# Performance work log

Hardware: AMD Instinct MI355X
Metric: run time of the kernel (lower is better)

Reference implementation:

```python
"""Two layers of a hybrid decoder trunk with parallel gated token mixers.

Input  x: (BATCH, SEQ, D_MODEL) float32 residual stream.
Output  : (BATCH, SEQ, D_MODEL) after DEPTH layers and a final RMSNorm.

16 learned meta tokens are prepended before layer 0 and dropped at the end.
The working sequence is [112 masked pad | 16 meta | SEQ real]. The meta tokens
thus form their own leading partial chunk and real frames keep their
128-aligned chunk boundaries.

Each layer has three sub-layers:
  h += 1/2 * SwiGLU_1(RMSNorm(h))                      (macaron first half)
  h += Mixer(RMSNorm(h))                               (parallel gated mixers)
  h += 1/2 * SwiGLU_2(RMSNorm(h))                      (macaron second half)

Mixer(u):
  One combined projection u @ w_in is partitioned into
  [ret q | ret k | ret v | ret gate | sb q | sb k | sb v | gate A | gate B].
  Branch A is multi-scale retention, computed chunkwise-recurrently. It uses
  rotary q/k, GroupNorm and a swish gate, then a projection to D_MODEL.
  Branch B is stick-breaking attention. It has no positional encoding and is
  strictly causal; it is computed over 128-query blocks and then projected
  to D_MODEL.
  The merge is y = sigmoid(gA) * yA + sigmoid(gB) * yB, followed by y @ w_out.
"""
import jax, jax.numpy as jnp
from jax import lax
import numpy as np

D_MODEL = 1024
BATCH = 4
SEQ = 4096
DEPTH = 2

N_META = 16
CHUNK = 128
RET_HEADS = 8
RET_DK = D_MODEL // (2 * RET_HEADS)
RET_DV = 2 * RET_DK
SB_HEADS = 8
SB_DH = D_MODEL // (2 * SB_HEADS)
D_FF = ((8 * D_MODEL // 3 + 255) // 256) * 256
ROPE_BASE = 10000.0
EPS = 1e-6

COL_SIZES = [RET_HEADS * RET_DK, RET_HEADS * RET_DK, RET_HEADS * RET_DV, RET_HEADS * RET_DV,
             SB_HEADS * SB_DH, SB_HEADS * SB_DH, SB_HEADS * SB_DH, D_MODEL, D_MODEL]
D_IN = int(sum(COL_SIZES))
SPLITS = [int(s) for s in np.cumsum(COL_SIZES)[:-1]]


def rmsnorm(x, g):
    xf = x.astype(jnp.float32)
    r = lax.rsqrt(jnp.mean(xf * xf, axis=-1, keepdims=True) + EPS)
    return (xf * r).astype(x.dtype) * g


def swiglu(x, w_gu, w_down):
    a, b = jnp.split(x @ w_gu, 2, axis=-1)
    return (jax.nn.silu(a) * b) @ w_down


def rotary(t, pos):
    dh = t.shape[-1]
    freqs = ROPE_BASE ** (-jnp.arange(0, dh, 2, dtype=jnp.float32) / dh)
    ang = pos[:, None] * freqs[None, :]
    cos, sin = jnp.cos(ang), jnp.sin(ang)
    tf = t.astype(jnp.float32)
    t1, t2 = tf[..., : dh // 2], tf[..., dh // 2:]
    return jnp.concatenate([t1 * cos - t2 * sin, t1 * sin + t2 * cos], axis=-1).astype(t.dtype)


def retention(q, k, v, valid):
    """Chunkwise-recurrent multi-scale retention.
    q, k: (B, H, L, dk); v: (B, H, L, dv); valid: (L,) bool. Returns (B, H, L, dv) float32."""
    B, H, L, dk = q.shape
    dv = v.shape[-1]
    N = L // CHUNK
    log_gamma = jnp.log(1.0 - 2.0 ** (-5.0 - jnp.arange(H, dtype=jnp.float32)))
    vmask = valid.astype(jnp.float32)[None, None, :, None]
    qf = q.astype(jnp.float32).reshape(B, H, N, CHUNK, dk)
    kf = (k.astype(jnp.float32) * vmask * dk ** -0.5).reshape(B, H, N, CHUNK, dk)
    vf = (v.astype(jnp.float32) * vmask).reshape(B, H, N, CHUNK, dv)
    idx = jnp.arange(CHUNK, dtype=jnp.float32)
    diff = idx[:, None] - idx[None, :]
    decay = jnp.where(diff >= 0, jnp.exp(log_gamma[:, None, None] * jnp.maximum(diff, 0.0)), 0.0)
    scores = jnp.einsum('bhncd,bhnsd->bhncs', qf, kf) * decay[None, :, None]
    o_intra = jnp.einsum('bhncs,bhnse->bhnce', scores, vf)
    k_decay = jnp.exp(log_gamma[:, None] * (CHUNK - 1 - idx)[None, :])
    kv = jnp.einsum('bhnsd,bhnse->bhnde', kf * k_decay[None, :, None, :, None], vf)
    chunk_decay = jnp.exp(log_gamma * CHUNK)[None, :, None, None]

    def step(R, kv_n):
        return R * chunk_decay + kv_n, R

    _, R_prev = lax.scan(step, jnp.zeros((B, H, dk, dv), jnp.float32), jnp.moveaxis(kv, 2, 0))
    R_prev = jnp.moveaxis(R_prev, 0, 2)
    q_decay = jnp.exp(log_gamma[:, None] * (idx + 1.0)[None, :])
    o_cross = jnp.einsum('bhncd,bhnde->bhnce', qf, R_prev) * q_decay[None, :, None, :, None]
    return (o_intra + o_cross).reshape(B, H, L, dv)


def stick_breaking(q, k, v, valid):
    """Strictly causal stick-breaking attention over 128-query blocks.
    A[t,s] = sigmoid(z_ts) * prod_{s<j<t} (1 - sigmoid(z_tj)), computed in log space.
    q, k, v: (B, H, L, dh); valid: (L,) bool. Returns (B, H, L, dh) float32."""
    B, H, L, dh = q.shape
    NB = L // CHUNK
    kf = k.astype(jnp.float32)
    vf = v.astype(jnp.float32)
    qb = jnp.moveaxis(q.astype(jnp.float32).reshape(B, H, NB, CHUNK, dh), 2, 0)
    kpos = jnp.arange(L)
    scale = dh ** -0.5

    def block(args):
        q_blk, n = args
        qpos = n * CHUNK + jnp.arange(CHUNK)
        z = jnp.einsum('bhqd,bhkd->bhqk', q_blk, kf) * scale
        mask = ((kpos[None, :] < qpos[:, None]) & valid[None, :])[None, None]
        log_1mb = jnp.where(mask, jax.nn.log_sigmoid(-z), 0.0)
        acc = lax.cumsum(log_1mb, axis=3, reverse=True) - log_1mb
        a = jnp.where(mask, jnp.exp(jax.nn.log_sigmoid(z) + acc), 0.0)
        return jnp.einsum('bhqk,bhkd->bhqd', a, vf)

    o = lax.map(block, (qb, jnp.arange(NB)))
    return jnp.moveaxis(o, 0, 2).reshape(B, H, L, dh)


def mixer(u, w_in, ret_gn, w_ret_proj, w_sb_proj, w_out, pos, valid):
    B, L, _ = u.shape
    rq, rk, rv, rg, sq, sk, sv, ga, gb = jnp.split(u @ w_in, SPLITS, axis=-1)

    def heads(t, n):
        return t.reshape(B, L, n, -1).transpose(0, 2, 1, 3)

    o_r = retention(rotary(heads(rq, RET_HEADS), pos), rotary(heads(rk, RET_HEADS), pos),
                    heads(rv, RET_HEADS), valid)
    mu = jnp.mean(o_r, axis=-1, keepdims=True)
    var = jnp.mean(jnp.square(o_r - mu), axis=-1, keepdims=True)
    o_r = ((o_r - mu) * lax.rsqrt(var + EPS)).transpose(0, 2, 1, 3).reshape(B, L, RET_HEADS * RET_DV)
    y_ret = (jax.nn.silu(rg) * (o_r.astype(u.dtype) * ret_gn)) @ w_ret_proj
    o_s = stick_breaking(heads(sq, SB_HEADS), heads(sk, SB_HEADS), heads(sv, SB_HEADS), valid)
    y_sb = o_s.transpose(0, 2, 1, 3).reshape(B, L, SB_HEADS * SB_DH).astype(u.dtype) @ w_sb_proj
    return (jax.nn.sigmoid(ga) * y_ret + jax.nn.sigmoid(gb) * y_sb) @ w_out


def setup_inputs(seed: int = 0) -> dict:
    key = jax.random.key(seed)
    ks = jax.random.split(key, 20)
    f32 = jnp.float32

    def w(k, shape, fan_in):
        return jax.random.normal(k, shape, f32) * fan_in ** -0.5

    def gain(k, shape):
        return 1.0 + 0.01 * jax.random.normal(k, shape, f32)

    return {
        "x": jax.random.normal(ks[0], (BATCH, SEQ, D_MODEL), f32),
        "meta": jax.random.normal(ks[1], (N_META, D_MODEL), f32),
        "ffn1_norm": gain(ks[2], (DEPTH, D_MODEL)),
        "ffn1_w_gu": w(ks[3], (DEPTH, D_MODEL, 2 * D_FF), D_MODEL),
        "ffn1_w_down": w(ks[4], (DEPTH, D_FF, D_MODEL), D_FF),
        "mix_norm": gain(ks[5], (DEPTH, D_MODEL)),
        "w_in": w(ks[6], (DEPTH, D_MODEL, D_IN), D_MODEL),
        "ret_gn": gain(ks[7], (DEPTH, RET_HEADS * RET_DV)),
        "w_ret_proj": w(ks[8], (DEPTH, RET_HEADS * RET_DV, D_MODEL), RET_HEADS * RET_DV),
        "w_sb_proj": w(ks[9], (DEPTH, SB_HEADS * SB_DH, D_MODEL), SB_HEADS * SB_DH),
        "w_out": w(ks[10], (DEPTH, D_MODEL, D_MODEL), D_MODEL),
        "ffn2_norm": gain(ks[11], (DEPTH, D_MODEL)),
        "ffn2_w_gu": w(ks[12], (DEPTH, D_MODEL, 2 * D_FF), D_MODEL),
        "ffn2_w_down": w(ks[13], (DEPTH, D_FF, D_MODEL), D_FF),
        "final_norm": gain(ks[14], (D_MODEL,)),
    }


def reference(x, meta, ffn1_norm, ffn1_w_gu, ffn1_w_down, mix_norm, w_in, ret_gn,
              w_ret_proj, w_sb_proj, w_out, ffn2_norm, ffn2_w_gu, ffn2_w_down, final_norm):
    B, S, D = x.shape
    pad = CHUNK - N_META
    h = jnp.concatenate([jnp.zeros((B, pad, D), x.dtype),
                         jnp.broadcast_to(meta.astype(x.dtype)[None], (B, N_META, D)), x], axis=1)
    L = S + CHUNK
    idx = jnp.arange(L)
    valid = idx >= pad
    pos = (idx - pad).astype(jnp.float32)
    for l in range(DEPTH):
        h = h + 0.5 * swiglu(rmsnorm(h, ffn1_norm[l]), ffn1_w_gu[l], ffn1_w_down[l])
        h = h + mixer(rmsnorm(h, mix_norm[l]), w_in[l], ret_gn[l], w_ret_proj[l],
                      w_sb_proj[l], w_out[l], pos, valid)
        h = h + 0.5 * swiglu(rmsnorm(h, ffn2_norm[l]), ffn2_w_gu[l], ffn2_w_down[l])
    h = rmsnorm(h, final_norm)
    return h[:, CHUNK:]
```

## Files before the change

### kernel.hip

```cpp
#include <hip/hip_runtime.h>
#include <hip/hip_cooperative_groups.h>
#include <cstdio>
#include <cstdint>
namespace cg = cooperative_groups;

constexpr int DM = 1024, NBATCH = 4, SEQ = 4096, LSEQ = 4224, DFF = 2816, DIN = 6656;
constexpr int MR = NBATCH * SEQ;
constexpr int MX = NBATCH * 128;
constexpr int M = MR + MX;
constexpr float EPS = 1e-6f;
constexpr float LOG2E = 1.4426950408889634f;
constexpr float SBC2 = 0.125f * LOG2E;

constexpr size_t MiB = 1u << 20;
constexpr size_t WS_CTL = 0, CTL_ZERO_BYTES = 1 * MiB;
constexpr size_t WS_TAB = 1 * MiB;
constexpr size_t WS_SS = 3 * MiB;
constexpr size_t WS_HSIDE = 4 * MiB;
constexpr size_t WS_W = 6 * MiB;
constexpr size_t W_GU1 = 0, W_DN1 = W_GU1 + (size_t)2 * DFF * DM * 2, W_IN = W_DN1 + (size_t)DM * DFF * 2, W_RET = W_IN + (size_t)DIN * DM * 2,
                 W_SB = W_RET + (size_t)DM * DM * 2, W_OUT = W_SB + (size_t)DM * 512 * 2, W_GU2 = W_OUT + (size_t)DM * DM * 2, W_DN2 = W_GU2 + (size_t)2 * DFF * DM * 2,
                 W_END = W_DN2 + (size_t)DM * DFF * 2;
static_assert(W_END <= 52 * MiB, "weights");
constexpr size_t WS_HB = 58 * MiB;
// ... 523 lines not shown
        for (int dt = 0; dt < 2; ++dt)
#pragma unroll
            for (int g = 0; g < 4; ++g) { u32x2 w; w.x = cvtpk(o[dt][4 * g], o[dt][4 * g + 1]); w.y = cvtpk(o[dt][4 * g + 2], o[dt][4 * g + 3]); *(u32x2*)(op + 32 * dt + 8 * g) = w; } }
    __syncthreads();
}
}
namespace retk {
typedef short bf16x8 __attribute__((ext_vector_type(8)));
typedef float f32x16 __attribute__((ext_vector_type(16)));
typedef float f32x4 __attribute__((ext_vector_type(4)));
typedef float f32x2 __attribute__((ext_vector_type(2)));
typedef unsigned u32x2 __attribute__((ext_vector_type(2)));
typedef unsigned u32x4 __attribute__((ext_vector_type(4)));
constexpr int KSTR = 144, TSTR = 272;
constexpr int K_OFF = 0, KDT_OFF = 128 * KSTR, VT_OFF = KDT_OFF + 64 * TSTR, RT_OFF = VT_OFF + 128 * TSTR, GN_OFF = RT_OFF + 128 * KSTR, LDS_END = GN_OFF + 2048;
static_assert(LDS_END <= 131072, "retention LDS");
using sbk::cvtpk;
__device__ __forceinline__ int crow(int i, int hi) { return (i & 3) + 8 * (i >> 2) + 4 * hi; }
__device__ __forceinline__ float loggamma2(int h) { return __builtin_amdgcn_logf(1.0f - __builtin_amdgcn_exp2f(-5.0f - (float)h)); }
__device__ __forceinline__ void scatter_t(LAS unsigned char* base, int ch, int ls, const u32x4& v) {
    LAS unsigned short* d = (LAS unsigned short*)(base + (8 * ch) * TSTR + ls * 2); const unsigned* w = (const unsigned*)&v;
#pragma unroll
    for (int e = 0; e < 4; ++e) { d[(2 * e) * (TSTR / 2)] = (unsigned short)(w[e] & 0xffffu); d[(2 * e + 1) * (TSTR / 2)] = (unsigned short)(w[e] >> 16); }
}

__device__ __forceinline__ void kv_item(unsigned char* ws, LAS unsigned char* lds, int b, int h, int n, int tid) {
    const int lane = tid & 63, wave = __builtin_amdgcn_readfirstlane(tid >> 6), r = lane & 31, hi = lane >> 5, et = wave >> 1, dtl = wave & 1;
    const unsigned short* RK = (const unsigned short*)(ws + WS_RK); const unsigned short* RV = (const unsigned short*)(ws + WS_RV);
    const int ls = tid & 127, lc = tid >> 7; const int rowbase = n > 0 ? b * 4096 + 128 * (n - 1) : MR - 112;
    const float lg = loggamma2(h), kdec = __builtin_amdgcn_exp2f((float)(127 - ls) * lg);
    u32x4 kreg[2], vreg[4];
    const bool kvalid = n > 0 || ls >= 112;
#pragma unroll
    for (int i = 0; i < 2; ++i) kreg[i] = kvalid ? *(const u32x4*)(RK + (size_t)(rowbase + ls) * 512 + 64 * h + 8 * (lc + 4 * i)) : (u32x4){0u, 0u, 0u, 0u};
#pragma unroll
    for (int i = 0; i < 4; ++i) vreg[i] = kvalid ? *(const u32x4*)(RV + (size_t)(rowbase + ls) * 1024 + 128 * h + 8 * (lc + 4 * i)) : (u32x4){0u, 0u, 0u, 0u};
#pragma unroll
    for (int i = 0; i < 2; ++i) { const unsigned* kw = (const unsigned*)&kreg[i]; u32x4 kd;  unsigned* kdp = (unsigned*)&kd;
#pragma unroll
        for (int e = 0; e < 4; ++e) kdp[e] = cvtpk(__builtin_bit_cast(float, kw[e] << 16) * kdec, __builtin_bit_cast(float, kw[e] & 0xffff0000u) * kdec);
        scatter_t(lds + KDT_OFF, lc + 4 * i, ls, kd); }
#pragma unroll
    for (int i = 0; i < 4; ++i) scatter_t(lds + VT_OFF, lc + 4 * i, ls, vreg[i]);
    __syncthreads();
    f32x16 rs;
#pragma unroll
    for (int i = 0; i < 16; ++i) rs[i] = 0.f;
    { LAS const unsigned char* ap = lds + VT_OFF + (32 * et + r) * TSTR + hi * 16; LAS const unsigned char* bp = lds + KDT_OFF + (32 * dtl + r) * TSTR + hi * 16;
#pragma unroll
      for (int ks = 0; ks < 8; ++ks) rs = __builtin_amdgcn_mfma_f32_32x32x16_bf16(*(LAS const bf16x8*)(ap + 32 * ks), *(LAS const bf16x8*)(bp + 32 * ks), rs, 0, 0, 0); }
    u32x4 o0, o1; unsigned* p0 = (unsigned*)&o0; unsigned* p1 = (unsigned*)&o1;
#pragma unroll
    for (int e = 0; e < 4; ++e) { p0[e] = cvtpk(rs[2 * e], rs[2 * e + 1]); p1[e] = cvtpk(rs[8 + 2 * e], rs[8 + 2 * e + 1]); }
    u32x4* dst = (u32x4*)(ws + WS_KV + ((size_t)((b * 8 + h) * 33 + n) * 8 + wave) * 2048) + 2 * lane;
    dst[0] = o0; dst[1] = o1;
    __syncthreads();
}

__device__ __forceinline__ void out_item(unsigned char* ws, const float* ret_gn, LAS unsigned char* lds, int b, int h, int n, int tid) {
    const int lane = tid & 63, wave = __builtin_amdgcn_readfirstlane(tid >> 6), r = lane & 31, hi = lane >> 5;
    const int rb = wave & 3, dh = wave >> 2, et = wave >> 1, dtl = wave & 1;
    const unsigned short* RQ = (const unsigned short*)(ws + WS_RQ); const unsigned short* RK = (const unsigned short*)(ws + WS_RK); const unsigned short* RV = (const unsigned short*)(ws + WS_RV);
    unsigned short* RG = (unsigned short*)(ws + WS_RG);
    const float lg = loggamma2(h);
    const float cd = __builtin_amdgcn_exp2f(128.0f * lg), qdec = __builtin_amdgcn_exp2f((float)(32 * rb + r + 1) * lg);
    const int ls = tid & 127, lc = tid >> 7; const int rowbase = n > 0 ? b * 4096 + 128 * (n - 1) : MR - 112;
    u32x4 kreg[2], vreg[4]; bf16x8 qf[4];
    const bool kvalid = n > 0 || ls >= 112;
#pragma unroll
    for (int i = 0; i < 2; ++i) kreg[i] = kvalid ? *(const u32x4*)(RK + (size_t)(rowbase + ls) * 512 + 64 * h + 8 * (lc + 4 * i)) : (u32x4){0u, 0u, 0u, 0u};
#pragma unroll
    for (int i = 0; i < 4; ++i) vreg[i] = kvalid ? *(const u32x4*)(RV + (size_t)(rowbase + ls) * 1024 + 128 * h + 8 * (lc + 4 * i)) : (u32x4){0u, 0u, 0u, 0u};
    const bool qvalid = n > 0 || (32 * rb + r) >= 112;
#pragma unroll
    for (int s = 0; s < 4; ++s) qf[s] = qvalid ? *(const bf16x8*)(RQ + (size_t)(rowbase + 32 * rb + r) * 512 + 64 * h + 16 * s + 8 * hi) : (bf16x8){0, 0, 0, 0, 0, 0, 0, 0};
    unsigned short* gp = RG + (size_t)(rowbase + 32 * rb + r) * 1024 + 128 * h + 64 * dh + 4 * hi; const float* gnp = ret_gn + 128 * h + 64 * dh + 4 * hi;
    u32x2 rgv[8];
#pragma unroll
    for (int j = 0; j < 8; ++j) rgv[j] = qvalid ? *(const u32x2*)(gp + 32 * (j >> 2) + 8 * (j & 3)) : (u32x2){0u, 0u};
    f32x16 rs;
#pragma unroll
    for (int i = 0; i < 16; ++i) rs[i] = 0.f;
    { const u32x4* src = (const u32x4*)(ws + WS_KV + ((size_t)((b * 8 + h) * 33) * 8 + wave) * 2048) + 2 * lane;
#pragma unroll 8
      for (int m = 0; m < n; ++m) { const u32x4 a0 = src[(size_t)m * 1024], a1 = src[(size_t)m * 1024 + 1]; const unsigned* q0 = (const unsigned*)&a0; const unsigned* q1 = (const unsigned*)&a1;
#pragma unroll
          for (int e = 0; e < 4; ++e) { rs[2 * e] = rs[2 * e] * cd + __builtin_bit_cast(float, q0[e] << 16); rs[2 * e + 1] = rs[2 * e + 1] * cd + __builtin_bit_cast(float, q0[e] & 0xffff0000u);
              rs[8 + 2 * e] = rs[8 + 2 * e] * cd + __builtin_bit_cast(float, q1[e] << 16); rs[8 + 2 * e + 1] = rs[8 + 2 * e + 1] * cd + __builtin_bit_cast(float, q1[e] & 0xffff0000u); } } }
#pragma unroll
    for (int i = 0; i < 2; ++i) *(LAS u32x4*)(lds + K_OFF + ls * KSTR + (lc + 4 * i) * 16) = kreg[i];
#pragma unroll
    for (int i = 0; i < 4; ++i) scatter_t(lds + VT_OFF, lc + 4 * i, ls, vreg[i]);
#pragma unroll
    for (int i = 0; i < 16; i += 2) { const unsigned w = cvtpk(rs[i], rs[i + 1]);
        *(LAS unsigned short*)(lds + RT_OFF + (32 * et + crow(i, hi)) * KSTR + (32 * dtl + r) * 2) = (unsigned short)(w & 0xffffu);
        *(LAS unsigned short*)(lds + RT_OFF + (32 * et + crow(i + 1, hi)) * KSTR + (32 * dtl + r) * 2) = (unsigned short)(w >> 16); }
    __syncthreads();
    f32x16 o[2];
#pragma unroll
    for (int i = 0; i < 16; ++i) { o[0][i] = 0.f; o[1][i] = 0.f; }
#pragma unroll 1
    for (int sb = 0; sb <= rb; ++sb) {
        f32x16 p;
#pragma unroll
        for (int i = 0; i < 16; ++i) p[i] = 0.f;
        LAS const unsigned char* kp = lds + K_OFF + (32 * sb + r) * KSTR + hi * 16;
#pragma unroll
        for (int s = 0; s < 4; ++s) p = __builtin_amdgcn_mfma_f32_32x32x16_bf16(*(LAS const bf16x8*)(kp + 32 * s), qf[s], p, 0, 0, 0);
        unsigned pw[8]; const int dl0 = 32 * (rb - sb) + r;
#pragma unroll
        for (int i = 0; i < 16; i += 2) { const int d0 = dl0 - crow(i, hi), d1 = d0 - 1;
            const float a0 = d0 >= 0 ? p[i] * __builtin_amdgcn_exp2f((float)d0 * lg) : 0.f, a1 = d1 >= 0 ? p[i + 1] * __builtin_amdgcn_exp2f((float)d1 * lg) : 0.f;
            pw[i >> 1] = cvtpk(a0, a1); }
        const u32x4 pb0 = {pw[0], pw[1], pw[2], pw[3]}, pb1 = {pw[4], pw[5], pw[6], pw[7]};
#pragma unroll
        for (int e2 = 0; e2 < 2; ++e2) {
            LAS const unsigned char* vp = lds + VT_OFF + (32 * (2 * dh + e2) + r) * TSTR + (32 * sb + 4 * hi) * 2;
            const u32x2 a0 = *(LAS const u32x2*)(vp), a1 = *(LAS const u32x2*)(vp + 16), b0 = *(LAS const u32x2*)(vp + 32), b1 = *(LAS const u32x2*)(vp + 48);
            const u32x4 v0 = {a0.x, a0.y, a1.x, a1.y}, v1 = {b0.x, b0.y, b1.x, b1.y};
            o[e2] = __builtin_amdgcn_mfma_f32_32x32x16_bf16(__builtin_bit_cast(bf16x8, v0), __builtin_bit_cast(bf16x8, pb0), o[e2], 0, 0, 0);
            o[e2] = __builtin_amdgcn_mfma_f32_32x32x16_bf16(__builtin_bit_cast(bf16x8, v1), __builtin_bit_cast(bf16x8, pb1), o[e2], 0, 0, 0);
        }
    }
    if (n > 0) {
#pragma unroll
        for (int e2 = 0; e2 < 2; ++e2) { f32x16 x;
#pragma unroll
            for (int i = 0; i < 16; ++i) x[i] = 0.f;
            LAS const unsigned char* rp = lds + RT_OFF + (32 * (2 * dh + e2) + r) * KSTR + hi * 16;
#pragma unroll
            for (int s = 0; s < 4; ++s) x = __builtin_amdgcn_mfma_f32_32x32x16_bf16(*(LAS const bf16x8*)(rp + 32 * s), qf[s], x, 0, 0, 0);
#pragma unroll
            for (int i = 0; i < 16; ++i) o[e2][i] += x[i] * qdec; }
    }
    float s1 = 0.f, s2 = 0.f;
#pragma unroll
    for (int i = 0; i < 16; ++i) { s1 += o[0][i] + o[1][i]; s2 += o[0][i] * o[0][i] + o[1][i] * o[1][i]; }
    s1 += __shfl_xor(s1, 32); s2 += __shfl_xor(s2, 32);
    LAS f32x2* gnx = (LAS f32x2*)(lds + GN_OFF);
    if (hi == 0) gnx[dh * 128 + 32 * rb + r] = (f32x2){s1, s2};
    __syncthreads();
    { const f32x2 ot = gnx[(dh ^ 1) * 128 + 32 * rb + r]; s1 += ot.x; s2 += ot.y; }
    const float mu = s1 * (1.0f / 128.0f); const float rstd = __builtin_amdgcn_rsqf(fmaxf(s2 * (1.0f / 128.0f) - mu * mu, 0.f) + EPS);
#pragma unroll
    for (int e2 = 0; e2 < 2; ++e2)
#pragma unroll
        for (int g = 0; g < 4; ++g) { const f32x4 gv = *(const f32x4*)(gnp + 32 * e2 + 8 * g); const u32x2 rg = rgv[4 * e2 + g];
            const float y0 = (o[e2][4 * g] - mu) * rstd * gv[0] * __builtin_bit_cast(float, rg.x << 16), y1 = (o[e2][4 * g + 1] - mu) * rstd * gv[1] * __builtin_bit_cast(float, rg.x & 0xffff0000u);
            const float y2 = (o[e2][4 * g + 2] - mu) * rstd * gv[2] * __builtin_bit_cast(float, rg.y << 16), y3 = (o[e2][4 * g + 3] - mu) * rstd * gv[3] * __builtin_bit_cast(float, rg.y & 0xffff0000u);
            u32x2 w; w.x = cvtpk(y0, y1); w.y = cvtpk(y2, y3); if (qvalid) *(u32x2*)(gp + 32 * e2 + 8 * g) = w; }
    __syncthreads();
}

constexpr int N_SB = 512, N_KV = 32 * 33, N_ITEMS1 = N_SB + N_KV + 8, N_ITEMS2 = 32 * 32 + 8;
template <int PHASE> __device__ __forceinline__ void mixer_phase(unsigned char* ws, const float* ret_gn, LAS unsigned char* lds, volatile LAS unsigned* slot, unsigned* ctr, int tid_in) {
    int tid = tid_in; asm volatile("" : "+v"(tid));
    for (;;) {
        __syncthreads();
        if (tid == 0) slot[0] = __hip_atomic_fetch_add(ctr, 1u, __ATOMIC_RELAXED, __HIP_MEMORY_SCOPE_AGENT);
        __syncthreads();
        const int idx = (int)slot[0];
        if (PHASE == 1) {
            if (idx >= N_ITEMS1) break;
            if (idx < N_SB) { const int j = 15 - (idx >> 5), bh = idx & 31; sbk::sb_unit(ws, lds, bh >> 3, bh & 7, 128 + 256 * j, 256, tid); }
            else if (idx < N_SB + N_KV) { const int q = idx - N_SB, bh = q / 33, n = q - 33 * bh; kv_item(ws, lds, bh >> 3, bh & 7, n, tid); }
            else { const int hh = idx - N_SB - N_KV; sbk::sb_unit(ws, lds, 0, hh, 0, 128, tid); }
        } else {
            if (idx >= N_ITEMS2) break;
            if (idx < 1024) { const int n = 32 - idx / 32, bh = idx & 31; out_item(ws, ret_gn, lds, bh >> 3, bh & 7, n, tid); }
            else out_item(ws, ret_gn, lds, 0, idx - 1024, 0, tid);
        }
    }
}
}
namespace mini {
typedef short bf16x8 __attribute__((ext_vector_type(8)));
typedef float f32x4 __attribute__((ext_vector_type(4)));
typedef unsigned u32x2 __attribute__((ext_vector_type(2)));
using pg8::cvt_pk_bf16; using pg8::ss_t; using pg8::rowscale; using pg8::fsigmoid; using pg8::bflo; using pg8::bfhi;
template <int K> __device__ __forceinline__ f32x4 part(const unsigned short* A, const unsigned short* B, int wave, int lane) {
    constexpr int nks = K >> 8;
    const int rr = lane & 15, kg = lane >> 4;
    const unsigned short* ap = A + (size_t)rr * K + 32 * nks * wave + 8 * kg; const unsigned short* bp = B + (size_t)rr * K + 32 * nks * wave + 8 * kg;
    bf16x8 av[nks], bv[nks];
#pragma unroll
    for (int ks = 0; ks < nks; ++ks) { av[ks] = *(const bf16x8*)(ap + 32 * ks); bv[ks] = *(const bf16x8*)(bp + 32 * ks); }
    f32x4 acc = {0.f, 0.f, 0.f, 0.f};
#pragma unroll
    for (int ks = 0; ks < nks; ++ks) acc = __builtin_amdgcn_mfma_f32_16x16x32_bf16(bv[ks], av[ks], acc, 0, 0, 0);
    return acc;
}
template <bool TWO, int K0, int K1> __device__ __forceinline__ void task(LAS unsigned char* lds, const unsigned short* A0, const unsigned short* B0, const unsigned short* A1, const unsigned short* B1,
                                                          f32x4& r0, f32x4& r1, int wave, int lane) {
    LAS f32x4* red = (LAS f32x4*)lds;
    const f32x4 p0 = part<K0>(A0, B0, wave, lane); red[wave * 64 + lane] = p0;
    if (TWO) { const f32x4 p1 = part<K1>(A1, B1, wave, lane); red[512 + wave * 64 + lane] = p1; }
    __syncthreads();
    if (wave == 0) { f32x4 s = red[lane], t = {0.f, 0.f, 0.f, 0.f};
#pragma unroll
        for (int w = 1; w < 8; ++w) s = s + red[w * 64 + lane];
        if (TWO) { t = red[512 + lane];
#pragma unroll
            for (int w = 1; w < 8; ++w) t = t + red[512 + w * 64 + lane]; }
        r0 = s; r1 = t; }
}
__device__ __forceinline__ void st4(unsigned short* p, f32x4 v) { u32x2 w; w.x = cvt_pk_bf16(v[0], v[1]); w.y = cvt_pk_bf16(v[2], v[3]); *(u32x2*)p = w; }

__device__ __forceinline__ void gu(unsigned char* ws, LAS unsigned char* lds, const unsigned short* Wt, const ss_t* ss, int vcu, int G, int tid_in) {
    int tid = tid_in; asm volatile("" : "+v"(tid)); asm volatile("" : "+s"(vcu)); const int lane = tid & 63, wave = __builtin_amdgcn_readfirstlane(tid >> 6), row = lane & 15, cq = lane >> 4;
    const unsigned short* A = (const unsigned short*)(ws + WS_HB) + (size_t)MR * 1024;
    for (int t = vcu; t < 176; t += G) { const int f0 = 16 * t, wr = 256 * (f0 >> 7) + (f0 & 127); f32x4 a, b;
        task<true, 1024, 1024>(lds, A, Wt + (size_t)wr * 1024, A, Wt + (size_t)(wr + 128) * 1024, a, b, wave, lane);
        if (wave == 0) { const float r = rowscale(ss, MR + row); f32x4 o;
#pragma unroll
            for (int e = 0; e < 4; ++e) { const float x = a[e] * r, y = b[e] * r; o[e] = x * fsigmoid(x) * y; }
            st4((unsigned short*)(ws + WS_ACT) + (size_t)(MR + row) * 2816 + f0 + 4 * cq, o); }
        __syncthreads(); }
}
template <int K> __device__ __forceinline__ void resid(unsigned char* ws, LAS unsigned char* lds, const unsigned short* A, const unsigned short* Wt, ss_t* ssn, float s, int vcu, int G, int tid_in) {
    int tid = tid_in; asm volatile("" : "+v"(tid)); asm volatile("" : "+s"(vcu)); const int lane = tid & 63, wave = __builtin_amdgcn_readfirstlane(tid >> 6), row = lane & 15, cq = lane >> 4;
    for (int t = vcu; t < 64; t += G) { f32x4 a, b;
        task<false, K, 256>(lds, A + (size_t)MR * K, Wt + (size_t)(16 * t) * K, nullptr, nullptr, a, b, wave, lane);
        if (wave == 0) { float* hp = (float*)(ws + WS_HSIDE) + (size_t)row * 1024 + 16 * t + 4 * cq; f32x4 v = *(const f32x4*)hp; v = v + a * s; *(f32x4*)hp = v;
            st4((unsigned short*)(ws + WS_HB) + (size_t)(MR + row) * 1024 + 16 * t + 4 * cq, v);
            float sq = (v[0] * v[0] + v[1] * v[1]) + (v[2] * v[2] + v[3] * v[3]); sq += __shfl_xor(sq, 16); sq += __shfl_xor(sq, 32);
            if (cq == 0) atomicAdd(ssn + MR + row, (ss_t)(sq * 1048576.0f + 0.5f)); }
        __syncthreads(); }
}
__device__ __forceinline__ void inproj(unsigned char* ws, LAS unsigned char* lds, const unsigned short* Wt, const ss_t* ss, bool first, int vcu, int G, int tid_in) {
    int tid = tid_in; asm volatile("" : "+v"(tid)); asm volatile("" : "+s"(vcu)); const int lane = tid & 63, wave = __builtin_amdgcn_readfirstlane(tid >> 6), row = lane & 15, cq = lane >> 4;
    const unsigned short* A = (const unsigned short*)(ws + WS_HB) + (size_t)MR * 1024;
    const int nrot = first ? 32 : 0, c_lo = first ? 1024 : 4608, nplain = first ? 224 : 128;
    for (int t = vcu; t < nrot + nplain; t += G) { f32x4 a, b;
        if (t < nrot) { const int qk = t >> 4, head = (t >> 1) & 7, d0 = 16 * (t & 1); const int wr = 256 * (2 * qk + (head >> 2)) + 32 * (head & 3) + d0;
            task<true, 1024, 1024>(lds, A, Wt + (size_t)wr * 1024, A, Wt + (size_t)(wr + 128) * 1024, a, b, wave, lane);
            if (wave == 0) { const float r = rowscale(ss, MR + row) * (qk ? 0.125f : 1.0f); const int d = d0 + 4 * cq; const float* tp = (const float*)(ws + WS_TAB) + ((size_t)(112 + row) * 32 + d) * 2; f32x4 o1, o2;
#pragma unroll
                for (int e = 0; e < 4; ++e) { const float c = tp[2 * e], s = tp[2 * e + 1], t1 = a[e] * r, t2 = b[e] * r; o1[e] = t1 * c - t2 * s; o2[e] = t1 * s + t2 * c; }
                unsigned short* op = (unsigned short*)(ws + (qk ? WS_RK : WS_RQ)) + (size_t)(MR + row) * 512 + 64 * head + d; st4(op, o1); st4(op + 32, o2); }
        } else { const int c0 = c_lo + 16 * (t - nrot);
            task<false, 1024, 256>(lds, A, Wt + (size_t)c0 * 1024, nullptr, nullptr, a, b, wave, lane);
            if (wave == 0) { size_t off; int pitch, cb, act; float sc = 1.0f;
                if (c0 < 2048) { off = WS_RV; pitch = 1024; cb = 1024; act = 0; } else if (c0 < 3072) { off = WS_RG; pitch = 1024; cb = 2048; act = 1; }
                else if (c0 < 3584) { off = WS_SQ; pitch = 512; cb = 3072; act = 0; sc = SBC2; } else if (c0 < 4096) { off = WS_SK; pitch = 512; cb = 3584; act = 0; }
                else if (c0 < 4608) { off = WS_SV; pitch = 512; cb = 4096; act = 0; } else if (c0 < 5632) { off = WS_GA; pitch = 1024; cb = 4608; act = 2; } else { off = WS_GB; pitch = 1024; cb = 5632; act = 2; }
                const float r = rowscale(ss, MR + row) * sc; f32x4 o;
#pragma unroll
                for (int e = 0; e < 4; ++e) { float v = a[e] * r; if (act == 1) v = v * fsigmoid(v); else if (act == 2) v = fsigmoid(v); o[e] = v; }
                st4((unsigned short*)(ws + off) + (size_t)(MR + row) * pitch + (c0 - cb) + 4 * cq, o); }
        }
        __syncthreads(); }
}
__device__ __forceinline__ void proj(unsigned char* ws, LAS unsigned char* lds, const unsigned short* Wret, const unsigned short* Wsb, int vcu, int G, int tid_in) {
    int tid = tid_in; asm volatile("" : "+v"(tid)); asm volatile("" : "+s"(vcu)); const int lane = tid & 63, wave = __builtin_amdgcn_readfirstlane(tid >> 6), row = lane & 15, cq = lane >> 4;
    for (int t = vcu; t < 64; t += G) { f32x4 a, b;
        task<true, 1024, 512>(lds, (const unsigned short*)(ws + WS_RG) + (size_t)MR * 1024, Wret + (size_t)(16 * t) * 1024, (const unsigned short*)(ws + WS_SQ) + (size_t)MR * 512, Wsb + (size_t)(16 * t) * 512, a, b, wave, lane);
        if (wave == 0) { const size_t o = (size_t)(MR + row) * 1024 + 16 * t + 4 * cq; const u32x2 ga = *(const u32x2*)((const unsigned short*)(ws + WS_GA) + o), gb = *(const u32x2*)((const unsigned short*)(ws + WS_GB) + o);
            f32x4 y; y[0] = bflo(ga.x) * a[0] + bflo(gb.x) * b[0]; y[1] = bfhi(ga.x) * a[1] + bfhi(gb.x) * b[1]; y[2] = bflo(ga.y) * a[2] + bflo(gb.y) * b[2]; y[3] = bfhi(ga.y) * a[3] + bfhi(gb.y) * b[3];
            st4((unsigned short*)(ws + WS_Y) + o, y); }
        __syncthreads(); }
}
}
#ifndef PHMASK
#define PHMASK 0xFFFF
#endif
struct Args { In in; float* out; unsigned char* ws; int ph_lo, ph_hi; };
__global__ void __launch_bounds__(NWAVES * 64, 2) fwd_mega(Args args) {
    extern __shared__ __attribute__((aligned(16))) unsigned char lds_raw[];
    LAS unsigned char* lds = (LAS unsigned char*)lds_raw;
    volatile LAS unsigned* MISC = (volatile LAS unsigned*)(lds + MISC_OFF);
    const int tid = threadIdx.x, lane = tid & 63, wave = __builtin_amdgcn_readfirstlane(tid >> 6);
    const int G = gridDim.x; const int bx = blockIdx.x; const int vcu = (G % 8 == 0) ? (bx % 8) * (G / 8) + bx / 8 : bx;
    for (int u = tid; u < 64; u += NWAVES * 64) MISC[u] = 0u;
    __syncthreads();
    unsigned char* ws = args.ws; const In& in = args.in;
    XcdBarrier bar = xcd_barrier_post((unsigned*)(ws + WS_CTL) + CW_BAR, MISC + 8);
    const int gw = vcu * NWAVES + wave, NGW = G * NWAVES;
    pg8::ss_t* ssb = (pg8::ss_t*)(ws + WS_SS);
    pg8::bf16_t* HB = (pg8::bf16_t*)(ws + WS_HB);
    float* hside = (float*)(ws + WS_HSIDE);
#define WPTR(off) ((const pg8::bf16_t*)(ws + WS_W + (off)))
#define GRID_BAR() xcd_barrier(bar)

    convert_range(in, 0, CV_GU1, CV_GU2, ws, lds, gw, NGW, wave, lane);
    init_rows(in, args.out, ws, gw, NGW, lane);
    if (args.ph_lo == 0x7ead) cg::this_grid().sync(); else GRID_BAR();

#pragma unroll
    for (int l = 0; l < 2; ++l) {
        const pg8::ss_t* ss_a = ssb + (size_t)(3 * l) * M; pg8::ss_t* ss_b = ssb + (size_t)(3 * l + 1) * M; pg8::ss_t* ss_c = ssb + (size_t)(3 * l + 2) * M; pg8::ss_t* ss_d = ssb + (size_t)(3 * l + 3) * M;
        #if PHMASK & 1
        mini::gu(ws, lds, (const unsigned short*)WPTR(W_GU1), ss_a, vcu, G, tid);
        { pg8::Gemm g{HB, WPTR(W_GU1), MR, 2 * DFF, DM}; pg8::StaticOrder S; S.init(MR, 2 * DFF, G, bx);
          pg8::EpiSwiGLU E{(pg8::bf16_t*)(ws + WS_ACT), ss_a};
          pg8::gemm_phase<pg8::EpiSwiGLU, pg8::StaticOrder, true, true>(lds, g, S, E); }
          if (G == 256) { int bxs = bx; asm volatile("" : "+s"(bxs)); const int sgw = (bxs - 128) * NWAVES + wave; if (bxs >= 128) {        convert_range(in, l, CV_DN1, CV_DN2, ws, lds, sgw, 1024, wave, lane); convert_range(in, l, CV_IN, CV_RSO, ws, lds, sgw, 1024, wave, lane); } }
          else { convert_range(in, l, CV_DN1, CV_DN2, ws, lds, gw, NGW, wave, lane); convert_range(in, l, CV_IN, CV_RSO, ws, lds, gw, NGW, wave, lane); }

#endif
        GRID_BAR();
        #if PHMASK & 2
        mini::resid<DFF>(ws, lds, (const unsigned short*)(ws + WS_ACT), (const unsigned short*)WPTR(W_DN1), ss_b, 0.5f, vcu, G, tid);
        { pg8::Gemm g{(const pg8::bf16_t*)(ws + WS_ACT), WPTR(W_DN1), MR, DM, DFF}; pg8::StaticOrder S; S.init(MR, DM, G, bx);
          pg8::EpiResid E{l == 0 ? in.x : (const float*)args.out, args.out, HB, ss_b, 0.5f};
          pg8::gemm_phase<pg8::EpiResid, pg8::StaticOrder, true, true>(lds, g, S, E); }

#endif
        GRID_BAR();
        #if PHMASK & 4
        mini::inproj(ws, lds, (const unsigned short*)WPTR(W_IN), ss_b, true, vcu, G, tid);
        { pg8::Gemm g{HB, WPTR(W_IN), MR, 4608, DM}; pg8::StaticOrder S; S.init(MR, 4608, G, bx);
          pg8::EpiIn E{ws, ss_b, 0};
          pg8::gemm_phase<pg8::EpiIn, pg8::StaticOrder, true, true>(lds, g, S, E); }
          if (G == 256) { int bxs = bx; asm volatile("" : "+s"(bxs)); const int sgw = (bxs - 128) * NWAVES + wave; if (bxs >= 128) {        convert_range(in, l, CV_RSO, CV_END, ws, lds, sgw, 1024, wave, lane); convert_range(in, l, CV_GU2, CV_DN1, ws, lds, sgw, 1024, wave, lane); } }
          else { convert_range(in, l, CV_RSO, CV_END, ws, lds, gw, NGW, wave, lane); convert_range(in, l, CV_GU2, CV_DN1, ws, lds, gw, NGW, wave, lane); }

#endif
        GRID_BAR();
        #if PHMASK & 8
        retk::mixer_phase<1>(ws, in.ret_gn + l * 1024, lds, MISC + 16, (unsigned*)(ws + WS_CTL) + CW_Q + 128 * l, tid);
        GRID_BAR();
        retk::mixer_phase<2>(ws, in.ret_gn + l * 1024, lds, MISC + 16, (unsigned*)(ws + WS_CTL) + CW_Q + 128 * l + 64, tid);

// ... 74 lines not shown
```

Before: 2.233 ms.

## Group retention output chunks four per work item with running state prefix

Phase-2 retention output work is regrouped so each work item handles four consecutive chunks of one batch-head. It computes the decayed recurrent state prefix once and updates it incrementally, instead of re-summing all prior chunk KV states per chunk. The next chunk's K/V are prefetched into registers while the current chunk computes. The meta-chunk output items move into phase 1 to fill its tail. This cuts redundant prefix summation and scheduling overhead, but gives fewer, larger work items, which can worsen load balance across CUs.

```diff
diff --git a/kernel.hip b/kernel.hip
--- a/kernel.hip
+++ b/kernel.hip
@@ -699,7 +699,115 @@
     __syncthreads();
 }
 
-constexpr int N_SB = 512, N_KV = 32 * 33, N_ITEMS1 = N_SB + N_KV + 8, N_ITEMS2 = 32 * 32 + 8;
+__device__ __forceinline__ void out_group(unsigned char* ws, const float* ret_gn, LAS unsigned char* lds, int b, int h, int g, int tid) {
+    const int lane = tid & 63, wave = __builtin_amdgcn_readfirstlane(tid >> 6), r = lane & 31, hi = lane >> 5;
+    const int rb = wave & 3, dh = wave >> 2, et = wave >> 1, dtl = wave & 1;
+    const unsigned short* RQ = (const unsigned short*)(ws + WS_RQ); const unsigned short* RK = (const unsigned short*)(ws + WS_RK); const unsigned short* RV = (const unsigned short*)(ws + WS_RV);
+    unsigned short* RG = (unsigned short*)(ws + WS_RG);
+    const float lg = loggamma2(h);
+    const float cd = __builtin_amdgcn_exp2f(128.0f * lg), qdec = __builtin_amdgcn_exp2f((float)(32 * rb + r + 1) * lg);
+    const int ls = tid & 127, lc = tid >> 7; const int n0 = 4 * g + 1;
+    u32x4 kreg[2], vreg[4];
+    { const int rowbase = b * 4096 + 128 * (n0 - 1);
+#pragma unroll
+      for (int i = 0; i < 2; ++i) kreg[i] = *(const u32x4*)(RK + (size_t)(rowbase + ls) * 512 + 64 * h + 8 * (lc + 4 * i));
+#pragma unroll
+      for (int i = 0; i < 4; ++i) vreg[i] = *(const u32x4*)(RV + (size_t)(rowbase + ls) * 1024 + 128 * h + 8 * (lc + 4 * i)); }
+    const u32x4* kvsrc = (const u32x4*)(ws + WS_KV + ((size_t)((b * 8 + h) * 33) * 8 + wave) * 2048) + 2 * lane;
+    f32x16 rs;
+#pragma unroll
+    for (int i = 0; i < 16; ++i) rs[i] = 0.f;
+#pragma unroll 8
+    for (int m = 0; m < n0; ++m) { const u32x4 a0 = kvsrc[(size_t)m * 1024], a1 = kvsrc[(size_t)m * 1024 + 1]; const unsigned* q0 = (const unsigned*)&a0; const unsigned* q1 = (const unsigned*)&a1;
+#pragma unroll
+        for (int e = 0; e < 4; ++e) { rs[2 * e] = rs[2 * e] * cd + __builtin_bit_cast(float, q0[e] << 16); rs[2 * e + 1] = rs[2 * e + 1] * cd + __builtin_bit_cast(float, q0[e] & 0xffff0000u);
+            rs[8 + 2 * e] = rs[8 + 2 * e] * cd + __builtin_bit_cast(float, q1[e] << 16); rs[8 + 2 * e + 1] = rs[8 + 2 * e + 1] * cd + __builtin_bit_cast(float, q1[e] & 0xffff0000u); } }
+    const float* gnp = ret_gn + 128 * h + 64 * dh + 4 * hi;
+#pragma unroll 1
+    for (int c = 0; c < 4; ++c) {
+        const int n = n0 + c; const int rowbase = b * 4096 + 128 * (n - 1);
+        bf16x8 qf[4];
+#pragma unroll
+        for (int s = 0; s < 4; ++s) qf[s] = *(const bf16x8*)(RQ + (size_t)(rowbase + 32 * rb + r) * 512 + 64 * h + 16 * s + 8 * hi);
+        unsigned short* gp = RG + (size_t)(rowbase + 32 * rb + r) * 1024 + 128 * h + 64 * dh + 4 * hi;
+        u32x2 rgv[8];
+#pragma unroll
+        for (int j = 0; j < 8; ++j) rgv[j] = *(const u32x2*)(gp + 32 * (j >> 2) + 8 * (j & 3));
+#pragma unroll
+        for (int i = 0; i < 2; ++i) *(LAS u32x4*)(lds + K_OFF + ls * KSTR + (lc + 4 * i) * 16) = kreg[i];
+#pragma unroll
+        for (int i = 0; i < 4; ++i) scatter_t(lds + VT_OFF, lc + 4 * i, ls, vreg[i]);
+#pragma unroll
+        for (int i = 0; i < 16; i += 2) { const unsigned w = cvtpk(rs[i], rs[i + 1]);
+            *(LAS unsigned short*)(lds + RT_OFF + (32 * et + crow(i, hi)) * KSTR + (32 * dtl + r) * 2) = (unsigned short)(w & 0xffffu);
+            *(LAS unsigned short*)(lds + RT_OFF + (32 * et + crow(i + 1, hi)) * KSTR + (32 * dtl + r) * 2) = (unsigned short)(w >> 16); }
+        __syncthreads();
+        const u32x4 kv0 = kvsrc[(size_t)n * 1024], kv1 = kvsrc[(size_t)n * 1024 + 1];
+        if (c < 3) { const int rbn = rowbase + 128;
+#pragma unroll
+            for (int i = 0; i < 2; ++i) kreg[i] = *(const u32x4*)(RK + (size_t)(rbn + ls) * 512 + 64 * h + 8 * (lc + 4 * i));
+#pragma unroll
+            for (int i = 0; i < 4; ++i) vreg[i] = *(const u32x4*)(RV + (size_t)(rbn + ls) * 1024 + 128 * h + 8 * (lc + 4 * i)); }
+        f32x16 o[2];
+#pragma unroll
+        for (int i = 0; i < 16; ++i) { o[0][i] = 0.f; o[1][i] = 0.f; }
+#pragma unroll 1
+        for (int sb = 0; sb <= rb; ++sb) {
+            f32x16 p;
+#pragma unroll
+            for (int i = 0; i < 16; ++i) p[i] = 0.f;
+            LAS const unsigned char* kp = lds + K_OFF + (32 * sb + r) * KSTR + hi * 16;
+#pragma unroll
+            for (int s = 0; s < 4; ++s) p = __builtin_amdgcn_mfma_f32_32x32x16_bf16(*(LAS const bf16x8*)(kp + 32 * s), qf[s], p, 0, 0, 0);
+            unsigned pw[8]; const int dl0 = 32 * (rb - sb) + r;
+#pragma unroll
+            for (int i = 0; i < 16; i += 2) { const int d0 = dl0 - crow(i, hi), d1 = d0 - 1;
+                const float a0 = d0 >= 0 ? p[i] * __builtin_amdgcn_exp2f((float)d0 * lg) : 0.f, a1 = d1 >= 0 ? p[i + 1] * __builtin_amdgcn_exp2f((float)d1 * lg) : 0.f;
+                pw[i >> 1] = cvtpk(a0, a1); }
+            const u32x4 pb0 = {pw[0], pw[1], pw[2], pw[3]}, pb1 = {pw[4], pw[5], pw[6], pw[7]};
+#pragma unroll
+            for (int e2 = 0; e2 < 2; ++e2) {
+                LAS const unsigned char* vp = lds + VT_OFF + (32 * (2 * dh + e2) + r) * TSTR + (32 * sb + 4 * hi) * 2;
+                const u32x2 a0 = *(LAS const u32x2*)(vp), a1 = *(LAS const u32x2*)(vp + 16), b0 = *(LAS const u32x2*)(vp + 32), b1 = *(LAS const u32x2*)(vp + 48);
+                const u32x4 v0 = {a0.x, a0.y, a1.x, a1.y}, v1 = {b0.x, b0.y, b1.x, b1.y};
+                o[e2] = __builtin_amdgcn_mfma_f32_32x32x16_bf16(__builtin_bit_cast(bf16x8, v0), __builtin_bit_cast(bf16x8, pb0), o[e2], 0, 0, 0);
+                o[e2] = __builtin_amdgcn_mfma_f32_32x32x16_bf16(__builtin_bit_cast(bf16x8, v1), __builtin_bit_cast(bf16x8, pb1), o[e2], 0, 0, 0);
+            }
+        }
+#pragma unroll
+        for (int e2 = 0; e2 < 2; ++e2) { f32x16 x;
+#pragma unroll
+            for (int i = 0; i < 16; ++i) x[i] = 0.f;
+            LAS const unsigned char* rp = lds + RT_OFF + (32 * (2 * dh + e2) + r) * KSTR + hi * 16;
+#pragma unroll
+            for (int s = 0; s < 4; ++s) x = __builtin_amdgcn_mfma_f32_32x32x16_bf16(*(LAS const bf16x8*)(rp + 32 * s), qf[s], x, 0, 0, 0);
+#pragma unroll
+            for (int i = 0; i < 16; ++i) o[e2][i] += x[i] * qdec; }
+        float s1 = 0.f, s2 = 0.f;
+#pragma unroll
+        for (int i = 0; i < 16; ++i) { s1 += o[0][i] + o[1][i]; s2 += o[0][i] * o[0][i] + o[1][i] * o[1][i]; }
+        s1 += __shfl_xor(s1, 32); s2 += __shfl_xor(s2, 32);
+        LAS f32x2* gnx = (LAS f32x2*)(lds + GN_OFF);
+        if (hi == 0) gnx[dh * 128 + 32 * rb + r] = (f32x2){s1, s2};
+        __syncthreads();
+        { const f32x2 ot = gnx[(dh ^ 1) * 128 + 32 * rb + r]; s1 += ot.x; s2 += ot.y; }
+        const float mu = s1 * (1.0f / 128.0f); const float rstd = __builtin_amdgcn_rsqf(fmaxf(s2 * (1.0f / 128.0f) - mu * mu, 0.f) + EPS);
+#pragma unroll
+        for (int e2 = 0; e2 < 2; ++e2)
+#pragma unroll
+            for (int gq = 0; gq < 4; ++gq) { const f32x4 gv = *(const f32x4*)(gnp + 32 * e2 + 8 * gq); const u32x2 rg = rgv[4 * e2 + gq];
+                const float y0 = (o[e2][4 * gq] - mu) * rstd * gv[0] * __builtin_bit_cast(float, rg.x << 16), y1 = (o[e2][4 * gq + 1] - mu) * rstd * gv[1] * __builtin_bit_cast(float, rg.x & 0xffff0000u);
+                const float y2 = (o[e2][4 * gq + 2] - mu) * rstd * gv[2] * __builtin_bit_cast(float, rg.y << 16), y3 = (o[e2][4 * gq + 3] - mu) * rstd * gv[3] * __builtin_bit_cast(float, rg.y & 0xffff0000u);
+                u32x2 w; w.x = cvtpk(y0, y1); w.y = cvtpk(y2, y3); *(u32x2*)(gp + 32 * e2 + 8 * gq) = w; }
+        { const unsigned* q0 = (const unsigned*)&kv0; const unsigned* q1 = (const unsigned*)&kv1;
+#pragma unroll
+          for (int e = 0; e < 4; ++e) { rs[2 * e] = rs[2 * e] * cd + __builtin_bit_cast(float, q0[e] << 16); rs[2 * e + 1] = rs[2 * e + 1] * cd + __builtin_bit_cast(float, q0[e] & 0xffff0000u);
+              rs[8 + 2 * e] = rs[8 + 2 * e] * cd + __builtin_bit_cast(float, q1[e] << 16); rs[8 + 2 * e + 1] = rs[8 + 2 * e + 1] * cd + __builtin_bit_cast(float, q1[e] & 0xffff0000u); } }
+    }
+    __syncthreads();
+}
+
+constexpr int N_SB = 512, N_KV = 32 * 33, N_ITEMS1 = N_SB + N_KV + 16, N_ITEMS2 = 256;
 template <int PHASE> __device__ __forceinline__ void mixer_phase(unsigned char* ws, const float* ret_gn, LAS unsigned char* lds, volatile LAS unsigned* slot, unsigned* ctr, int tid_in) {
     int tid = tid_in; asm volatile("" : "+v"(tid));
     for (;;) {
@@ -711,11 +819,11 @@
             if (idx >= N_ITEMS1) break;
             if (idx < N_SB) { const int j = 15 - (idx >> 5), bh = idx & 31; sbk::sb_unit(ws, lds, bh >> 3, bh & 7, 128 + 256 * j, 256, tid); }
             else if (idx < N_SB + N_KV) { const int q = idx - N_SB, bh = q / 33, n = q - 33 * bh; kv_item(ws, lds, bh >> 3, bh & 7, n, tid); }
-            else { const int hh = idx - N_SB - N_KV; sbk::sb_unit(ws, lds, 0, hh, 0, 128, tid); }
+            else if (idx < N_SB + N_KV + 8) { const int hh = idx - N_SB - N_KV; sbk::sb_unit(ws, lds, 0, hh, 0, 128, tid); }
+            else out_item(ws, ret_gn, lds, 0, idx - N_SB - N_KV - 8, 0, tid);
         } else {
             if (idx >= N_ITEMS2) break;
-            if (idx < 1024) { const int n = 32 - idx / 32, bh = idx & 31; out_item(ws, ret_gn, lds, bh >> 3, bh & 7, n, tid); }
-            else out_item(ws, ret_gn, lds, 0, idx - 1024, 0, tid);
+            { const int g = 7 - (idx >> 5), bh = idx & 31; out_group(ws, ret_gn, lds, bh >> 3, bh & 7, g, tid); }
         }
     }
 }
```

After: 2.158 ms. 1.03x faster.
